# Performance work log

Measured on AMD Instinct MI355X. Metric: run time of the kernel, lower is better.

The kernel has to match this reference:

```python
import jax
import jax.numpy as jnp
from jax import lax

D_MODEL = 1024
BATCH = 8
SEQ = 4096
DEPTH = 4

GRID_W = 64
CTX_LEN = 256
EPS = 1e-6

GLA_HEADS = 4
GLA_DK = 64
GLA_DV = 128
GLA_QK = GLA_HEADS * GLA_DK
GLA_V = GLA_HEADS * GLA_DV
GLA_RANK = 16
GLA_TAU = 16.0
GLA_CHUNK = 64

FNET_GROUPS = 4
FNET_GD = 64
FNET_W = FNET_GROUPS * FNET_GD

RG_HEADS = 4
RG_HD = 64
RG_W = RG_HEADS * RG_HD
RG_C = 8.0
CONV_W = 4
CONV_LEFT = 1

MIX_W = GLA_V + FNET_W + RG_W
D_FF = -(-8 * D_MODEL // (3 * 256)) * 256

OFF_K = GLA_QK
OFF_V = OFF_K + GLA_QK
OFF_DEC = OFF_V + GLA_V
OFF_OG = OFF_DEC + 2 * GLA_RANK
OFF_F = OFF_OG + GLA_V
OFF_RX = OFF_F + FNET_W
OFF_RG = OFF_RX + RG_W
N_IN = OFF_RG + RG_W
IN_SPLITS = (OFF_K, OFF_V, OFF_DEC, OFF_OG, OFF_F, OFF_RX, OFF_RG)


def rmsnorm(x, g):
    xf = x.astype(jnp.float32)
    y = xf * lax.rsqrt(jnp.mean(xf * xf, axis=-1, keepdims=True) + EPS)
    return (y * g.astype(jnp.float32)).astype(x.dtype)


def modulate(h, shift, scale):
    return h * (1 + scale) + shift


def rev(t):
    return jnp.flip(t, axis=1)


def swiglu(h, w_gate, w_up, w_down):
    return (jax.nn.silu(h @ w_gate) * (h @ w_up)) @ w_down


def gla_prepare(z_q, z_k, z_v, z_dec, w_dec, b_dec):
    B, T, _ = z_q.shape
    f32 = jnp.float32
    q = z_q.astype(f32).reshape(B, T, GLA_HEADS, GLA_DK) * (GLA_DK ** -0.5)
    k = z_k.astype(f32).reshape(B, T, GLA_HEADS, GLA_DK)
    v = z_v.astype(f32).reshape(B, T, GLA_HEADS, GLA_DV)
    lr = z_dec.astype(f32).reshape(B, T, 2, GLA_RANK)
    logit = jnp.einsum('btdr,drk->btdk', lr, w_dec.astype(f32)) + b_dec.astype(f32)
    log_a = (jax.nn.log_sigmoid(logit) / GLA_TAU).reshape(B, T, 2, GLA_HEADS, GLA_DK)
    return q, k, v, log_a[:, :, 0], log_a[:, :, 1]


def gla_scan(q, k, v, log_a, s0):
    B, T, H, _ = q.shape
    N = T // GLA_CHUNK

    def chunks(t):
        return t.reshape(B, N, GLA_CHUNK, H, t.shape[-1]).transpose(1, 0, 3, 2, 4)

    qc, kc, vc, gc = chunks(q), chunks(k), chunks(v), chunks(log_a)
    b = jnp.cumsum(gc, axis=3)
    b_last = b[:, :, :, -1:, :]
    q_t = qc * jnp.exp(b)
    k_t = kc * jnp.exp(-b)
    k_end = kc * jnp.exp(b_last - b)
    mask = jnp.tril(jnp.ones((GLA_CHUNK, GLA_CHUNK), dtype=bool))
    attn = jnp.where(mask, jnp.einsum('nbhik,nbhjk->nbhij', q_t, k_t), 0.0)
    o_intra = jnp.einsum('nbhij,nbhjv->nbhiv', attn, vc)

    def step(s, inp):
        q_n, k_n, v_n, d_n = inp
        o_n = jnp.einsum('bhik,bhkv->bhiv', q_n, s)
        s_new = s * d_n[:, :, 0, :, None] + jnp.einsum('bhjk,bhjv->bhkv', k_n, v_n)
        return s_new, o_n

    s_fin, o_inter = lax.scan(step, s0, (q_t, k_end, vc, jnp.exp(b_last)))
    o = (o_intra + o_inter).transpose(1, 0, 3, 2, 4).reshape(B, T, H, v.shape[-1])
    return o, s_fin


def gla_final_state(k, v, log_a):
    b = jnp.cumsum(log_a, axis=1)
    w = jnp.exp(b[:, -1:] - b)
    return jnp.einsum('bthk,bthv->bhkv', k * w, v)


def gla_norm_gate(o, z_og, g_gla):
    B, T = o.shape[:2]
    o = o * lax.rsqrt(jnp.mean(o * o, axis=-1, keepdims=True) + EPS) * g_gla.astype(jnp.float32)
    return o.reshape(B, T, GLA_V) * jax.nn.silu(z_og.astype(jnp.float32))


def fourier_mix(z_f):
    B, T, _ = z_f.shape
    fg = z_f.astype(jnp.float32).reshape(B, T, FNET_GROUPS, FNET_GD)
    y = jnp.fft.fft2(fg, axes=(1, 3), norm='ortho').real
    return y.reshape(B, T, FNET_W)


def short_conv(u, w, b):
    L = u.shape[2]
    up = jnp.pad(u, ((0, 0), (0, 0), (CONV_LEFT, CONV_W - 1 - CONV_LEFT), (0, 0)))
    w = w.astype(jnp.float32)
    out = b.astype(jnp.float32)
    for j in range(CONV_W):
        out = out + up[:, :, j:j + L] * w[j]
    return out


def rglru_coeffs(u, w_a, b_a, w_x, b_x, lam):
    B, T, _ = u.shape
    f32 = jnp.float32
    uh = u.reshape(B, T, RG_HEADS, RG_HD)
    r = jax.nn.sigmoid(jnp.einsum('bthi,hij->bthj', uh, w_a.astype(f32)).reshape(B, T, RG_W) + b_a.astype(f32))
    i = jax.nn.sigmoid(jnp.einsum('bthi,hij->bthj', uh, w_x.astype(f32)).reshape(B, T, RG_W) + b_x.astype(f32))
    log_a = -RG_C * r * jax.nn.softplus(-lam.astype(f32))
    return jnp.exp(log_a), jnp.sqrt(-jnp.expm1(2.0 * log_a)) * (i * u)


def _lin_combine(left, right):
    a_l, b_l = left
    a_r, b_r = right
    return a_l * a_r, a_r * b_l + b_r


def linear_scan(a, bx, h0):
    bx = bx.at[:, 0].add(a[:, 0] * h0)
    return lax.associative_scan(_lin_combine, (a, bx), axis=1)[1]


def rglru_bidir(u, w_rg_a, b_rg_a, w_rg_x, b_rg_x, rg_lam, h0_f, h0_b):
    a_f, bx_f = rglru_coeffs(u, w_rg_a[0], b_rg_a[0], w_rg_x[0], b_rg_x[0], rg_lam[0])
    a_b, bx_b = rglru_coeffs(u, w_rg_a[1], b_rg_a[1], w_rg_x[1], b_rg_x[1], rg_lam[1])
    h_f = linear_scan(a_f, bx_f, h0_f)
    h_b_rev = linear_scan(rev(a_b), rev(bx_b), h0_b)
    return h_f, h_b_rev


def combine_groups(o_gla, z_og, g_gla, z_f, h_rg, z_rg):
    y_gla = gla_norm_gate(o_gla, z_og, g_gla)
    y_f = fourier_mix(z_f)
    y_rg = h_rg * jax.nn.gelu(z_rg.astype(jnp.float32))
    return jnp.concatenate([y_gla, y_f, y_rg], axis=-1).astype(z_og.dtype)


def context_mixer(zc, w_dec, b_dec, g_gla, w_conv, b_conv, w_rg_a, b_rg_a, w_rg_x, b_rg_x, rg_lam, with_output):
    z_q, z_k, z_v, z_dec, z_og, z_f, z_rx, z_rg = jnp.split(zc, IN_SPLITS, axis=-1)
    B = zc.shape[0]
    q, k, v, la_f, la_b = gla_prepare(z_q, z_k, z_v, z_dec, w_dec, b_dec)
    u = short_conv(z_rx.astype(jnp.float32)[:, None], w_conv, b_conv)[:, 0]
    zeros_h = jnp.zeros((B, RG_W), jnp.float32)
    h_f, h_b_rev = rglru_bidir(u, w_rg_a, b_rg_a, w_rg_x, b_rg_x, rg_lam, zeros_h, zeros_h)
    if not with_output:
        states = (gla_final_state(k, v, la_f), gla_final_state(rev(k), rev(v), rev(la_b)),
                  h_f[:, -1], h_b_rev[:, -1])
        return states, None
    s0 = jnp.zeros((B, GLA_HEADS, GLA_DK, GLA_DV), jnp.float32)
    o_f, s_f = gla_scan(q, k, v, la_f, s0)
    o_b_rev, s_b = gla_scan(rev(q), rev(k), rev(v), rev(la_b), s0)
    y = combine_groups(o_f + rev(o_b_rev), z_og, g_gla, z_f, h_f + rev(h_b_rev), z_rg)
    return (s_f, s_b, h_f[:, -1], h_b_rev[:, -1]), y


def latent_mixer(zl, states, w_dec, b_dec, g_gla, w_conv, b_conv, w_rg_a, b_rg_a, w_rg_x, b_rg_x, rg_lam):
    z_q, z_k, z_v, z_dec, z_og, z_f, z_rx, z_rg = jnp.split(zl, IN_SPLITS, axis=-1)
    B, T, _ = zl.shape
    rows = T // GRID_W
    s_f, s_b, hf0, hb0 = states
    q, k, v, la_f, la_b = gla_prepare(z_q, z_k, z_v, z_dec, w_dec, b_dec)
    o_f, _ = gla_scan(q, k, v, la_f, s_f)
    o_b_rev, _ = gla_scan(rev(q), rev(k), rev(v), rev(la_b), s_b)
    u = short_conv(z_rx.astype(jnp.float32).reshape(B, rows, GRID_W, RG_W), w_conv, b_conv).reshape(B, T, RG_W)
    h_f, h_b_rev = rglru_bidir(u, w_rg_a, b_rg_a, w_rg_x, b_rg_x, rg_lam, hf0, hb0)
    return combine_groups(o_f + rev(o_b_rev), z_og, g_gla, z_f, h_f + rev(h_b_rev), z_rg)


def setup_inputs(seed: int = 0) -> dict:
    key = jax.random.key(seed)
    ks = jax.random.split(key, 26)
    D = D_MODEL

    def nrm(k, shape, s):
        return jax.random.normal(k, shape, jnp.float32) * s

    u = jax.random.uniform(ks[19], (DEPTH, 2, RG_W), jnp.float32, 0.9, 0.999)
    p = u ** (1.0 / RG_C)
    rg_lam = jnp.log(p) - jnp.log1p(-p)
    return {
        'x': nrm(ks[0], (BATCH, SEQ, D), 1.0),
        'c': nrm(ks[1], (BATCH, D), 1.0),
        'ctx': nrm(ks[2], (BATCH, CTX_LEN, D), 1.0),
        'c_ctx': nrm(ks[3], (D,), 1.0),
        'w_ada': nrm(ks[4], (DEPTH, D, 6 * D), D ** -0.5),
        'b_ada': nrm(ks[5], (DEPTH, 6 * D), 0.01),
        'g_pre_mix': 1.0 + nrm(ks[6], (DEPTH, D), 0.05),
        'g_post_mix': 1.0 + nrm(ks[7], (DEPTH, D), 0.05),
        'g_pre_ffn': 1.0 + nrm(ks[8], (DEPTH, D), 0.05),
        'g_post_ffn': 1.0 + nrm(ks[9], (DEPTH, D), 0.05),
        'w_in': nrm(ks[10], (DEPTH, D, N_IN), D ** -0.5),
        'w_dec': nrm(ks[11], (DEPTH, 2, GLA_RANK, GLA_QK), GLA_RANK ** -0.5),
        'b_dec': nrm(ks[12], (DEPTH, 2, GLA_QK), 0.1),
        'g_gla': 1.0 + nrm(ks[13], (DEPTH, GLA_DV), 0.05),
        'w_conv': nrm(ks[14], (DEPTH, CONV_W, RG_W), CONV_W ** -0.5),
        'b_conv': nrm(ks[15], (DEPTH, RG_W), 0.01),
        'w_rg_a': nrm(ks[16], (DEPTH, 2, RG_HEADS, RG_HD, RG_HD), RG_HD ** -0.5),
        'b_rg_a': nrm(ks[17], (DEPTH, 2, RG_W), 0.01),
        'w_rg_x': nrm(ks[18], (DEPTH, 2, RG_HEADS, RG_HD, RG_HD), RG_HD ** -0.5),
        'b_rg_x': nrm(ks[20], (DEPTH, 2, RG_W), 0.01),
        'rg_lam': rg_lam,
        'w_out': nrm(ks[21], (DEPTH, MIX_W, D), MIX_W ** -0.5),
        'w_ffn_gate': nrm(ks[22], (DEPTH, D, D_FF), D ** -0.5),
        'w_ffn_up': nrm(ks[23], (DEPTH, D, D_FF), D ** -0.5),
        'w_ffn_down': nrm(ks[24], (DEPTH, D_FF, D), D_FF ** -0.5),
    }


def reference(x, c, ctx, c_ctx, w_ada, b_ada, g_pre_mix, g_post_mix, g_pre_ffn, g_post_ffn,
              w_in, w_dec, b_dec, g_gla, w_conv, b_conv, w_rg_a, b_rg_a, w_rg_x, b_rg_x,
              rg_lam, w_out, w_ffn_gate, w_ffn_up, w_ffn_down):
    silu_c = jax.nn.silu(c)
    silu_cc = jax.nn.silu(c_ctx)
    h_ctx = ctx
    for l in range(DEPTH):
        last = l == DEPTH - 1
        mod = (silu_c @ w_ada[l] + b_ada[l])[:, None, :]
        mod_c = silu_cc @ w_ada[l] + b_ada[l]
        sh1, sc1, gt1, sh2, sc2, gt2 = jnp.split(mod, 6, axis=-1)
        csh1, csc1, cgt1, csh2, csc2, cgt2 = jnp.split(mod_c, 6, axis=-1)

        hc = modulate(rmsnorm(h_ctx, g_pre_mix[l]), csh1, csc1)
        states, yc = context_mixer(hc @ w_in[l], w_dec[l], b_dec[l], g_gla[l], w_conv[l], b_conv[l],
                                   w_rg_a[l], b_rg_a[l], w_rg_x[l], b_rg_x[l], rg_lam[l],
                                   with_output=not last)
        hl = modulate(rmsnorm(x, g_pre_mix[l]), sh1, sc1)
        yl = latent_mixer(hl @ w_in[l], states, w_dec[l], b_dec[l], g_gla[l], w_conv[l], b_conv[l],
                          w_rg_a[l], b_rg_a[l], w_rg_x[l], b_rg_x[l], rg_lam[l])
        x = x + gt1 * rmsnorm(yl @ w_out[l], g_post_mix[l])

        hf = modulate(rmsnorm(x, g_pre_ffn[l]), sh2, sc2)
        x = x + gt2 * rmsnorm(swiglu(hf, w_ffn_gate[l], w_ffn_up[l], w_ffn_down[l]), g_post_ffn[l])

# ... rest of the reference not shown
```

## Files before the change

### kernel.hip

```cpp
#include <hip/hip_runtime.h>
#include <hip/hip_cooperative_groups.h>
#include <cstdio>
#include <cstdint>
namespace cg = cooperative_groups;
namespace pg8 {
#define PG8_LAS __attribute__((address_space(3)))
typedef unsigned short bf16_t;
typedef short bf16x8 __attribute__((ext_vector_type(8)));
typedef float f32x4 __attribute__((ext_vector_type(4)));
typedef unsigned u32x4 __attribute__((ext_vector_type(4)));
constexpr int BM = 256, BK = 64, HALF = 128, HTB = HALF * BK * 2  , STAGE_BYTES = 8 * HTB, NXCD = 8, WGM = 8;

__host__ __device__ __forceinline__ int lds_byte(int r, int c) { const int st = (r >> 4) * 2 + (c >> 5), rr = r & 15, cc = c & 31, ob = rr * 64 + cc * 2; return st * 1024 + (ob ^ (((ob >> 9) & 1) << 5)); }
__host__ __device__ __forceinline__ void stage_rc(int b, int& R, int& C) { const int st = b / 1024, sb = b % 1024, swz = sb ^ (((sb >> 9) & 1) << 5); R = (st >> 1) * 16 + swz / 64; C = (st & 1) * 32 + (swz % 64) / 2; }
__host__ __device__ __forceinline__ int perm32(int rho) { const int n = rho >> 4, i = rho & 15; return 8 * (i >> 2) + 4 * n + (i & 3); }

struct Unit { int pm, pn; };
struct Gemm { const bf16_t* A; const bf16_t* Bt; int M, N, K; };

struct StaticOrder {
    int nM, nN, nwg, G, c;
    __host__ __device__ void init(int M, int N, int G_, int c_) { nM = M / BM; nN = N / BM; nwg = nM * nN; G = G_; c = c_; }
    __host__ __device__ bool next(int i, Unit& u) const {
        const long L = (long)i * G + c; if (L >= nwg) return false;
// ... 188 lines not shown
constexpr float EPS = 1e-6f;
constexpr int NTHREADS = 512, NWAVES = 8;
constexpr int LDS_BYTES = 147456 + 256;
constexpr int MISC_OFF = 147456;
constexpr int TAB_OFF = 147456 - 34816;

constexpr size_t MiB = 1u << 20;
constexpr size_t WS_WIN = 0, WS_WOUT = 20 * MiB, WS_WGU = 28 * MiB, WS_WDN = 72 * MiB, WS_MOD = 94 * MiB, WS_WRG = 95 * MiB, WS_DEC = 96 * MiB,
                 WS_RGS = 98 * MiB, WS_HST = 101 * MiB, WS_XC = 103 * MiB, WS_HY = 111 * MiB, WS_A = 179 * MiB, WS_B = 366 * MiB, WS_FZ = 434 * MiB, WS_END = 502 * MiB, WS_CTL = 510 * MiB, CTL_BYTES = 16384;

struct Params { const float* in[25]; float* out; unsigned char* ws; int ph_lo, ph_hi; };
enum { I_X = 0, I_C, I_CTX, I_CCTX, I_WADA, I_BADA, I_GPREMIX, I_GPOSTMIX, I_GPREFFN, I_GPOSTFFN, I_WIN, I_WDEC, I_BDEC, I_GGLA, I_WCONV, I_BCONV,
       I_WRGA, I_BRGA, I_WRGX, I_BRGX, I_RGLAM, I_WOUT, I_WGATE, I_WUP, I_WDOWN };

__device__ __forceinline__ int tid_opaque() { int t = threadIdx.x; asm volatile("" : "+v"(t)); return t; }
__device__ __forceinline__ unsigned f2bf(float f) { unsigned u = __builtin_bit_cast(unsigned, f); return (u + 0x7fffu + ((u >> 16) & 1u)) >> 16; }
__device__ __forceinline__ unsigned pk2(float lo, float hi) { return f2bf(lo) | (f2bf(hi) << 16); }
__device__ __forceinline__ float bflo(unsigned w) { return __builtin_bit_cast(float, w << 16); }
__device__ __forceinline__ float bfhi(unsigned w) { return __builtin_bit_cast(float, w & 0xffff0000u); }
__device__ __forceinline__ float bf1(unsigned short h) { return __builtin_bit_cast(float, (unsigned)h << 16); }
#define BFE(v, i) (((i) & 1) ? bfhi((v)[(i) >> 1]) : bflo((v)[(i) >> 1]))
__device__ __forceinline__ float wave_sum(float v) {
#pragma unroll
    for (int o = 1; o < 64; o <<= 1) v += __shfl_xor(v, o);
    return v;
}
__device__ __forceinline__ float sigmoidf_(float x) { return __builtin_amdgcn_rcpf(1.f + __expf(-x)); }
__device__ __forceinline__ bf16x8 ldv(const LAS bf16_t* p) { return *(const LAS bf16x8*)p; }
__device__ __forceinline__ bf16x8 ldv(const bf16_t* p) { return *(const bf16x8*)p; }
template <class PA, class PB> __device__ __forceinline__ void mma64(f32x16& acc, PA a, PB b) {
#pragma unroll
    for (int k0 = 0; k0 < 64; k0 += 16) acc = __builtin_amdgcn_mfma_f32_32x32x16_bf16(ldv(a + k0), ldv(b + k0), acc, 0, 0, 0);
}
#define ACC_ROW(reg, hi) (((reg) & 3) + 8 * ((reg) >> 2) + 4 * (hi))
#define ZERO16 ((f32x16){0.f,0.f,0.f,0.f,0.f,0.f,0.f,0.f,0.f,0.f,0.f,0.f,0.f,0.f,0.f,0.f})

__device__ __forceinline__ void transpose_item(const float* W, int N, bf16_t* WT, int ldk, int k0, int n0, int drow0, LAS float* scr, int lane) {
#pragma unroll 8
    for (int i = 0; i < 32; ++i) { const int kk = 2 * i + (lane >> 5); scr[kk * 33 + (lane & 31)] = W[(size_t)(k0 + kk) * N + n0 + (lane & 31)]; }
    asm volatile("s_waitcnt lgkmcnt(0)" ::: "memory");
    const int c = lane & 7;
#pragma unroll
    for (int j = 0; j < 4; ++j) { const int n = (lane >> 3) + 8 * j; const LAS float* s = scr + (8 * c) * 33 + n;
        u32x4 o; o.x = pk2(s[0 * 33], s[1 * 33]); o.y = pk2(s[2 * 33], s[3 * 33]); o.z = pk2(s[4 * 33], s[5 * 33]); o.w = pk2(s[6 * 33], s[7 * 33]);
        *(u32x4*)(WT + (size_t)(drow0 + n) * ldk + k0 + 8 * c) = o; }
    asm volatile("s_waitcnt lgkmcnt(0)" ::: "memory");
}
// ... 42 lines not shown
            for (int k = 0; k < 128; ++k) { const float wv = w[(size_t)k * 6144];
                a0 += s[k] * wv; a1 += s[1024 + k] * wv; a2 += s[2048 + k] * wv; a3 += s[3072 + k] * wv; a4 += s[4096 + k] * wv;
                a5 += s[5120 + k] * wv; a6 += s[6144 + k] * wv; a7 += s[7168 + k] * wv; a8 += s[8192 + k] * wv; }
            LAS float* rp = red + kg * 576 + cc;
            rp[0] = a0; rp[64] = a1; rp[128] = a2; rp[192] = a3; rp[256] = a4; rp[320] = a5; rp[384] = a6; rp[448] = a7; rp[512] = a8;
            __syncthreads();
            for (int i = tid; i < 576; i += NTHREADS) { float sum = 0.f;
#pragma unroll
                for (int g = 0; g < 8; ++g) sum += red[g * 576 + i];
                const int r = i >> 6, c2 = i & 63; MOD[((size_t)l * 9 + r) * 6144 + cb * 64 + c2] = sum + p.in[I_BADA][l * 6144 + cb * 64 + c2]; }
            __syncthreads();
        }
    }
}

__device__ __forceinline__ void rows_phase(const Params& p, const bool HAS_T, int nrows, const float* xlat_src, const float* xctx_src, const float* T, const float* gpost, const float* modT, int gt_off,
                                           bool want_h, const float* gpre, const float* modH, int sh_off, int sc_off) {
    const int tid = tid_opaque(), lane = tid & 63, wave = tid >> 6;
    const int gw = blockIdx.x * NWAVES + wave, NGW = gridDim.x * NWAVES;
    float* xlat_dst = p.out; float* xctx_dst = (float*)(p.ws + WS_XC); bf16_t* H = (bf16_t*)(p.ws + WS_HY);
    for (int row = gw; row < nrows; row += NGW) {
        const bool isctx = row >= NLAT; const int mrow = isctx ? 8 : (row >> 12);
        const float* xs = isctx ? xctx_src + (size_t)(row - NLAT) * D : xlat_src + (size_t)row * D;
        f32x4 x[4];
#pragma unroll
        for (int j = 0; j < 4; ++j) x[j] = *(const f32x4*)(xs + 4 * lane + 256 * j);
        if (HAS_T) {
            f32x4 t[4]; float ss = 0.f;
#pragma unroll
            for (int j = 0; j < 4; ++j) { t[j] = *(const f32x4*)(T + (size_t)row * D + 4 * lane + 256 * j); ss += t[j].x * t[j].x + t[j].y * t[j].y + t[j].z * t[j].z + t[j].w * t[j].w; }
            const float rstd = rsqrtf(wave_sum(ss) * (1.f / D) + EPS);
            const float* mt = modT + (size_t)mrow * 6144 + gt_off;
            float* xd = isctx ? xctx_dst + (size_t)(row - NLAT) * D : xlat_dst + (size_t)row * D;
#pragma unroll
            for (int j = 0; j < 4; ++j) { const f32x4 g = *(const f32x4*)(gpost + 4 * lane + 256 * j), gt = *(const f32x4*)(mt + 4 * lane + 256 * j);
                x[j] = x[j] + gt * (t[j] * rstd * g); *(f32x4*)(xd + 4 * lane + 256 * j) = x[j]; }
        }
        if (want_h) {
            float ss = 0.f;
#pragma unroll
            for (int j = 0; j < 4; ++j) ss += x[j].x * x[j].x + x[j].y * x[j].y + x[j].z * x[j].z + x[j].w * x[j].w;
            const float rstd = rsqrtf(wave_sum(ss) * (1.f / D) + EPS);
            const float* mh = modH + (size_t)mrow * 6144;
#pragma unroll
            for (int j = 0; j < 4; ++j) { const f32x4 g = *(const f32x4*)(gpre + 4 * lane + 256 * j), sh = *(const f32x4*)(mh + sh_off + 4 * lane + 256 * j), sc = *(const f32x4*)(mh + sc_off + 4 * lane + 256 * j);
// ... 35 lines not shown
        SEG[(0 * 4 + tq) * 64 + k] = la[15];
    } else {
#pragma unroll
        for (int i = 14; i >= 0; --i) la[i] += la[i + 1];
        SEG[(1 * 4 + tq) * 64 + k] = la[0];
    }
    __syncthreads();
    float off = 0.f, tot = 0.f;
#pragma unroll
    for (int q = 0; q < 4; ++q) { const float sv = SEG[(d * 4 + q) * 64 + k]; tot += sv; if (d == 0 ? (q < tq) : (q > tq)) off += sv; }
#pragma unroll
    for (int i = 0; i < 16; ++i) CUM[(d * 64 + tq * 16 + i) * 64 + k] = la[i] + off;
    if (tq == 0) TOT[d * 64 + k] = tot;
    __syncthreads();
}
__device__ __forceinline__ void gla_vt(LAS bf16_t* VT, const u32x4& v0, const u32x4& v1, int tid) {
    const int t = tid >> 3, vq = tid & 7;
#pragma unroll
    for (int i = 0; i < 8; ++i) { VT[(vq * 16 + i) * 72 + t] = (bf16_t)((i & 1) ? (v0[i >> 1] >> 16) : (v0[i >> 1] & 0xffffu));
        VT[(vq * 16 + 8 + i) * 72 + t] = (bf16_t)((i & 1) ? (v1[i >> 1] >> 16) : (v1[i >> 1] & 0xffffu)); }
}
#define GLA_PHASE_CONSTS() \
    const int tid = tid_opaque(), lane = tid & 63, wave = tid >> 6, r = lane & 31, hi = lane >> 5; \
    const bf16_t* Z = (const bf16_t*)(p.ws + WS_A); \
    float w[16]; float bias; \
    { const int d = tid >> 8, k = tid & 63; \
      _Pragma("unroll") for (int rr = 0; rr < 16; ++rr) w[rr] = p.in[I_WDEC][(((size_t)l * 2 + d) * 16 + rr) * 256 + h * 64 + k]; \
      bias = p.in[I_BDEC][((size_t)l * 2 + d) * 256 + h * 64 + k]; }

__device__ __forceinline__ void gla_g1_loop(const Params& p, LAS unsigned char* L, int l, int j0, int G, int nitems) {
    if (j0 >= nitems) return;
    const int h = j0 & 3;
    GLA_PHASE_CONSTS();
    LAS float* CUM = (LAS float*)(L + G_CUM); LAS float* TOT = (LAS float*)(L + G_TOT);
    LAS bf16_t* KEF = (LAS bf16_t*)(L + G_T0); LAS bf16_t* KEB = (LAS bf16_t*)(L + G_T0 + 9216); LAS bf16_t* VT = (LAS bf16_t*)(L + G_T0 + 18432);
    GlaIn cur = gla_load<false>(Z, j0 >> 2, h, tid);
    for (int j = j0; j < nitems; j += G) {
        const int cid = j >> 2;
        GlaIn nxt = cur; if (j + G < nitems) nxt = gla_load<false>(Z, (j + G) >> 2, h, tid);
        gla_decays(L, cur.zdec, w, bias, tid);
        { const int t = tid >> 3, kq = tid & 7;
#pragma unroll
          for (int i = 0; i < 8; ++i) { const int k = kq * 8 + i; const float kval = BFE(cur.kv, i);
              KEF[k * 72 + t] = (bf16_t)f2bf(kval * __expf(TOT[k] - CUM[t * 64 + k]));
              KEB[k * 72 + t] = (bf16_t)f2bf(kval * __expf(TOT[64 + k] - CUM[(64 + t) * 64 + k])); } }
        gla_vt(VT, cur.vv0, cur.vv1, tid);
        __syncthreads();
        const int dvb = wave & 3, dkb = wave >> 2;
        f32x16 accf = ZERO16, accb = ZERO16;
        const LAS bf16_t* aF = KEF + (dkb * 32 + r) * 72 + 8 * hi; const LAS bf16_t* aB = KEB + (dkb * 32 + r) * 72 + 8 * hi; const LAS bf16_t* bV = VT + (dvb * 32 + r) * 72 + 8 * hi;
        mma64(accf, aF, bV); mma64(accb, aB, bV);
        bf16_t* US = (bf16_t*)(p.ws + WS_B);
        bf16_t* uf = US + ((size_t)((cid * 4 + h) * 2 + 0) * 128 + dvb * 32 + r) * 64 + dkb * 32 + 4 * hi;
        bf16_t* ub = US + ((size_t)((cid * 4 + h) * 2 + 1) * 128 + dvb * 32 + r) * 64 + dkb * 32 + 4 * hi;
#pragma unroll
        for (int g = 0; g < 4; ++g) { u32x2 o; o.x = pk2(accf[4 * g], accf[4 * g + 1]); o.y = pk2(accf[4 * g + 2], accf[4 * g + 3]); *(u32x2*)(uf + 8 * g) = o;
            o.x = pk2(accb[4 * g], accb[4 * g + 1]); o.y = pk2(accb[4 * g + 2], accb[4 * g + 3]); *(u32x2*)(ub + 8 * g) = o; }
        if (tid < 128) ((float*)(p.ws + WS_DEC))[(size_t)((cid * 4 + h) * 2 + (tid >> 6)) * 64 + (tid & 63)] = __expf(TOT[tid]);
        __syncthreads();
        cur = nxt;
    }
}

__device__ __forceinline__ void gla_g2(const Params& p, int item) {
    const int gid = item * NTHREADS + tid_opaque(), dk4 = gid & 15, dv = (gid >> 4) & 127, seq = gid >> 11, dir = seq & 1, h = (seq >> 1) & 3, b = seq >> 3;
    bf16_t* US = (bf16_t*)(p.ws + WS_B); const float* DEC = (const float*)(p.ws + WS_DEC);
    float s0 = 0.f, s1 = 0.f, s2 = 0.f, s3 = 0.f;
#pragma unroll 17
    for (int s = 0; s < 68; ++s) {
        const int cid = scan_cid(b, dir, s); const size_t tile = (size_t)((cid * 4 + h) * 2 + dir);
        u32x2* up = (u32x2*)(US + (tile * 128 + dv) * 64 + dk4 * 4);
        const u32x2 u = *up; const f32x4 d = *(const f32x4*)(DEC + tile * 64 + dk4 * 4);
        u32x2 o; o.x = pk2(s0, s1); o.y = pk2(s2, s3); *up = o;
        s0 = s0 * d.x + bflo(u.x); s1 = s1 * d.y + bfhi(u.x); s2 = s2 * d.z + bflo(u.y); s3 = s3 * d.w + bfhi(u.y);
    }
}

__device__ __forceinline__ void gla_g3_loop(const Params& p, LAS unsigned char* L, int l, int j0, int G, int nitems) {
    if (j0 >= nitems) return;
    const int h = j0 & 3;
    GLA_PHASE_CONSTS();
    LAS float* CUM = (LAS float*)(L + G_CUM);
    LAS bf16_t* QF = (LAS bf16_t*)(L + G_T0); LAS bf16_t* KF = (LAS bf16_t*)(L + G_T0 + 9216); LAS bf16_t* QB = (LAS bf16_t*)(L + G_T0 + 18432); LAS bf16_t* KB = (LAS bf16_t*)(L + G_T0 + 27648);
    LAS bf16_t* VT = (LAS bf16_t*)(L + G_T0 + 36864); LAS bf16_t* AF = (LAS bf16_t*)(L + G_T0 + 55296); LAS bf16_t* AB = (LAS bf16_t*)(L + G_T0 + 64512);
    LAS float* OST = (LAS float*)L;
    float gg[16];
#pragma unroll
    for (int i = 0; i < 16; ++i) gg[i] = p.in[I_GGLA][l * 128 + (tid & 7) * 16 + i];
    GlaIn cur = gla_load<true>(Z, j0 >> 2, h, tid);
    for (int j = j0; j < nitems; j += G) {
        const int cid = j >> 2, r0 = cid * 64;
        GlaIn nxt = cur; if (j + G < nitems) nxt = gla_load<true>(Z, (j + G) >> 2, h, tid);
        gla_decays(L, cur.zdec, w, bias, tid);
        { const int t = tid >> 3, kq = tid & 7;
          float qf[8], kf[8], qb[8], kb[8];
#pragma unroll
          for (int i = 0; i < 8; ++i) { const int k = kq * 8 + i; const float q = BFE(cur.qv, i) * 0.125f, kk = BFE(cur.kv, i), bw = CUM[t * 64 + k], cw = CUM[(64 + t) * 64 + k];
              qf[i] = q * __expf(bw); kf[i] = kk * __expf(-bw); qb[i] = q * __expf(cw); kb[i] = kk * __expf(-cw); }
          u32x4 o;
          o.x = pk2(qf[0], qf[1]); o.y = pk2(qf[2], qf[3]); o.z = pk2(qf[4], qf[5]); o.w = pk2(qf[6], qf[7]); *(LAS u32x4*)(QF + t * 72 + kq * 8) = o;
          o.x = pk2(kf[0], kf[1]); o.y = pk2(kf[2], kf[3]); o.z = pk2(kf[4], kf[5]); o.w = pk2(kf[6], kf[7]); *(LAS u32x4*)(KF + t * 72 + kq * 8) = o;
          o.x = pk2(qb[0], qb[1]); o.y = pk2(qb[2], qb[3]); o.z = pk2(qb[4], qb[5]); o.w = pk2(qb[6], qb[7]); *(LAS u32x4*)(QB + t * 72 + kq * 8) = o;
          o.x = pk2(kb[0], kb[1]); o.y = pk2(kb[2], kb[3]); o.z = pk2(kb[4], kb[5]); o.w = pk2(kb[6], kb[7]); *(LAS u32x4*)(KB + t * 72 + kq * 8) = o; }
        gla_vt(VT, cur.vv0, cur.vv1, tid);
        __syncthreads();
        {
          const int bw = wave >> 2, ib = wave & 1, jb = (wave >> 1) & 1;
          f32x16 acc = ZERO16;
          const bool live = bw ? (jb >= ib) : (jb <= ib);
          if (live) { if (bw) mma64(acc, QB + (ib * 32 + r) * 72 + 8 * hi, KB + (jb * 32 + r) * 72 + 8 * hi); else mma64(acc, QF + (ib * 32 + r) * 72 + 8 * hi, KF + (jb * 32 + r) * 72 + 8 * hi); }
          LAS bf16_t* AT = bw ? AB : AF; const int jj = jb * 32 + r;
#pragma unroll
          for (int reg = 0; reg < 16; ++reg) { const int i = ib * 32 + ACC_ROW(reg, hi); const bool keep = bw ? (jj >= i) : (jj <= i); AT[i * 72 + jj] = (bf16_t)f2bf(keep ? acc[reg] : 0.f); } }
        __syncthreads();
        const int tb = wave & 1, dvb = wave >> 1;
        f32x16 acc = ZERO16;
        { const bf16_t* US = (const bf16_t*)(p.ws + WS_B);
          const bf16_t* sF = US + ((size_t)((cid * 4 + h) * 2 + 0) * 128 + dvb * 32 + r) * 64 + 8 * hi; const bf16_t* sB = US + ((size_t)((cid * 4 + h) * 2 + 1) * 128 + dvb * 32 + r) * 64 + 8 * hi;
          mma64(acc, QF + (tb * 32 + r) * 72 + 8 * hi, sF); mma64(acc, QB + (tb * 32 + r) * 72 + 8 * hi, sB);
          const LAS bf16_t* bV = VT + (dvb * 32 + r) * 72 + 8 * hi;
          mma64(acc, AF + (tb * 32 + r) * 72 + 8 * hi, bV); mma64(acc, AB + (tb * 32 + r) * 72 + 8 * hi, bV); }
#pragma unroll
        for (int reg = 0; reg < 16; ++reg) OST[(tb * 32 + ACC_ROW(reg, hi)) * 132 + dvb * 32 + r] = acc[reg];
        __syncthreads();
        { const int t = tid >> 3, part = tid & 7; float o[16]; float ss = 0.f;
#pragma unroll
          for (int i = 0; i < 16; ++i) { o[i] = OST[t * 132 + part * 16 + i]; ss += o[i] * o[i]; }
          ss += __shfl_xor(ss, 1); ss += __shfl_xor(ss, 2); ss += __shfl_xor(ss, 4);
          const float rstd = rsqrtf(ss * (1.f / 128.f) + EPS);
          bf16_t* Y = (bf16_t*)(p.ws + WS_HY) + (size_t)(r0 + t) * D + h * 128 + part * 16;
          float y[16];
#pragma unroll
          for (int i = 0; i < 8; ++i) { const float z0 = BFE(cur.og0, i), z1 = BFE(cur.og1, i);
              y[i] = o[i] * rstd * gg[i] * (z0 * __builtin_amdgcn_rcpf(1.f + __expf(-z0))); y[8 + i] = o[8 + i] * rstd * gg[8 + i] * (z1 * __builtin_amdgcn_rcpf(1.f + __expf(-z1))); }
          u32x4 wv; wv.x = pk2(y[0], y[1]); wv.y = pk2(y[2], y[3]); wv.z = pk2(y[4], y[5]); wv.w = pk2(y[6], y[7]); *(u32x4*)Y = wv;
          wv.x = pk2(y[8], y[9]); wv.y = pk2(y[10], y[11]); wv.z = pk2(y[12], y[13]); wv.w = pk2(y[14], y[15]); *(u32x4*)(Y + 8) = wv; }
// ... 120 lines not shown
          mma64(zr, aC, bA); mma64(zr, aS, bB); mma64(z1, aC, bB); mma64(z2, aS, bA);
          const int ta = tab * 8 + it * 2 + set, m = mb * 32 + r;
#pragma unroll
          for (int reg = 0; reg < 16; ++reg) { const int ka = kab * 32 + ACC_ROW(reg, hi), idx = (ta * ka) & 4095; const float cs = COST[idx], sn = COST[(idx + 3072) & 4095];
              const float re = zr[reg], im = z1[reg] - z2[reg];
              bf16_t* o = FZ + ((((size_t)(b * 4 + g) * 64 + ta) * 64 + ka) * 2) * 64 + m;
              o[0] = (bf16_t)f2bf(re * cs + im * sn); o[64] = (bf16_t)f2bf(im * cs - re * sn); } }
    }
    __syncthreads();
}
__device__ __forceinline__ void fourier_f2(const Params& p, LAS unsigned char* L, int b, int g, int kap) {
    const int tid = tid_opaque(), lane = tid & 63, wave = tid >> 6, r = lane & 31, hi = lane >> 5;
    const bf16_t* FZ = (const bf16_t*)(p.ws + WS_FZ);
    const LAS bf16_t* CM = (const LAS bf16_t*)(L + TAB_OFF); const LAS bf16_t* SM = (const LAS bf16_t*)(L + TAB_OFF + 9216);
#pragma unroll
    for (int j = 0; j < 4; ++j) { const int piece = tid + NTHREADS * j, set = piece >> 10, pp = piece & 1023, ta = pp >> 4, ri = (pp >> 3) & 1, mq = pp & 7, ka = kap * 2 + set;
        const u32x4 v = *(const u32x4*)(FZ + ((((size_t)(b * 4 + g) * 64 + ta) * 64 + ka) * 2 + ri) * 64 + mq * 8);
        LAS bf16_t* ZT = (LAS bf16_t*)(L + set * 18432 + ri * 9216);
#pragma unroll
        for (int i = 0; i < 8; ++i) ZT[(mq * 8 + i) * 72 + ta] = (bf16_t)((i & 1) ? (v[i >> 1] >> 16) : (v[i >> 1] & 0xffffu)); }
    __syncthreads();
    { const int set = wave >> 2, wl = wave & 3, kbb = wl & 1, mb = wl >> 1, ka = kap * 2 + set;
      const LAS bf16_t* ZR = (const LAS bf16_t*)(L + set * 18432); const LAS bf16_t* ZI = ZR + 4608;
      f32x16 acc = ZERO16;
      mma64(acc, CM + (kbb * 32 + r) * 72 + 8 * hi, ZR + (mb * 32 + r) * 72 + 8 * hi); mma64(acc, SM + (kbb * 32 + r) * 72 + 8 * hi, ZI + (mb * 32 + r) * 72 + 8 * hi);
      bf16_t* Y = (bf16_t*)(p.ws + WS_HY);
#pragma unroll
      for (int reg = 0; reg < 16; ++reg) { const int kb = kbb * 32 + ACC_ROW(reg, hi); Y[(size_t)(b * 4096 + ka + 64 * kb) * D + 512 + g * 64 + mb * 32 + r] = (bf16_t)f2bf(acc[reg] * (1.f / 512.f)); } }
    __syncthreads();
}
__device__ __forceinline__ void fourier_ctx(const Params& p, LAS unsigned char* L, int b, int g, int mq) {
    const int tid = tid_opaque();
    const bf16_t* Z = (const bf16_t*)(p.ws + WS_A);
    LAS bf16_t* XC = (LAS bf16_t*)L; LAS float* AC = (LAS float*)(L + 32768); LAS float* BC = (LAS float*)(L + 49152); const LAS float* COST = (const LAS float*)(L + TAB_OFF + 18432);
#pragma unroll
    for (int j = 0; j < 4; ++j) { const int piece = tid + NTHREADS * j, t = piece >> 3, cq = piece & 7;
        *(LAS u32x4*)(XC + t * 64 + cq * 8) = *(const u32x4*)(Z + (size_t)(NLAT + b * 256 + t) * NIN + OFF_F + g * 64 + cq * 8); }
    __syncthreads();
    const int mi = tid & 15, m = mq * 16 + mi, t0 = tid >> 4;
    for (int j = 0; j < 8; ++j) { const int t = t0 + 32 * j; float a = 0.f, bi = 0.f;
// ... 95 lines not shown
    const float* MOD = (const float*)(ws + WS_MOD);
    const int G = gridDim.x, bx = blockIdx.x;
    for (int ph = p.ph_lo; ph < p.ph_hi; ++ph) {
        if (ph == 0) { phase_prologue(p, L); if (PROBE_DUP & 64) { __syncthreads(); phase_prologue(p, L); } }
        else if (ph != 1) {
            const int l = (ph - 2) / 9, sub = (ph - 2) % 9; const bool last = (l == DEPTH - 1);
            const int mrows = last ? NLAT : MROWS, nchunk = last ? 512 : NCHUNK;
            const float* modl = MOD + (size_t)l * 9 * 6144;
            const float* xlat = (l == 0) ? p.in[I_X] : p.out; const float* xctx = (l == 0) ? p.in[I_CTX] : (const float*)(ws + WS_XC);
            const int dupbit = (sub == 0) ? 1 : (sub == 4) ? 2 : (sub == 6) ? 4 : (sub == 7) ? 8 : (sub == 1) ? 16 : (sub == 3) ? 32 : 0;
            for (int rep = 0; rep < ((PROBE_DUP & dupbit) ? 2 : 1); ++rep)
            switch (sub) {
            case 0: { pg8::Gemm g{(const bf16_t*)(ws + WS_HY), (const bf16_t*)(ws + WS_WIN) + (size_t)l * NINP * D, MROWS, NINP, D}; pg8::StaticOrder S; S.init(MROWS, NINP, G, bx);
                      pg8::EpiBf16N E{(bf16_t*)(ws + WS_A), NIN, NIN}; pg8::gemm_phase<pg8::EpiBf16N, pg8::StaticOrder, true, true>(L, g, S, E); } break;
            case 1: { fourier_tables(L);
                      for (int j = bx; j < 256; j += G) fourier_f1(p, L, j >> 5, (j >> 3) & 3, j & 7);
                      if (!last) for (int j = (bx + 128) % G; j < 128; j += G) fourier_ctx(p, L, j >> 4, (j >> 2) & 3, j & 3);
                      gla_g1_loop(p, L, l, bx, G, NCHUNK * 4);
                      rg_loop<false>(p, L, l, (bx + 128) % G, G, NCHUNK * 4); } break;
            case 2: { fourier_tables(L);
                      for (int j = bx; j < 256; j += G) gla_g2(p, j);
                      for (int j = bx; j < 8; j += G) rg_r2(p, j);
                      for (int j = bx; j < 1024; j += G) fourier_f2(p, L, j >> 7, (j >> 5) & 3, j & 31); } break;
            case 3: { const int nG = nchunk * 4;
                      gla_g3_loop(p, L, l, bx, G, nG);
                      rg_loop<true>(p, L, l, (bx + 128) % G, G, nG); } break;
            case 4: { pg8::Gemm g{(const bf16_t*)(ws + WS_HY), (const bf16_t*)(ws + WS_WOUT) + (size_t)l * D * D, mrows, D, D}; pg8::StaticOrder S; S.init(mrows, D, G, bx);
                      pg8::EpiF32 E{(float*)(ws + WS_B), D}; pg8::gemm_phase<pg8::EpiF32, pg8::StaticOrder, true, true>(L, g, S, E); } break;
            case 5: break;
            case 6: { pg8::Gemm g{(const bf16_t*)(ws + WS_HY), (const bf16_t*)(ws + WS_WGU) + (size_t)l * 2 * DFF * D, mrows, 2 * DFF, D}; pg8::StaticOrder S; S.init(mrows, 2 * DFF, G, bx);
                      pg8::EpiSwiGLU E{(bf16_t*)(ws + WS_A), DFF}; pg8::gemm_phase<pg8::EpiSwiGLU, pg8::StaticOrder, true, true>(L, g, S, E); } break;
            case 7: { pg8::Gemm g{(const bf16_t*)(ws + WS_A), (const bf16_t*)(ws + WS_WDN) + (size_t)l * D * DFF, mrows, D, DFF}; pg8::StaticOrder S; S.init(mrows, D, G, bx);
                      pg8::EpiF32 E{(float*)(ws + WS_B), D}; pg8::gemm_phase<pg8::EpiF32, pg8::StaticOrder, true, true>(L, g, S, E); } break;
            default: break;
            }
        }
        {
            const int l = (ph < 2) ? 0 : (ph - 2) / 9, sub = (ph < 2) ? -1 : (ph - 2) % 9; const bool last = (l == DEPTH - 1);
            if (ph == 1 || sub == 5 || sub == 8) {
                const bool has_t = (ph != 1), r2 = (sub == 8);
                const float* modl = MOD + (size_t)l * 9 * 6144;
                const float* xlat = (l == 0 && !r2) ? p.in[I_X] : p.out; const float* xctx = (l == 0 && !r2) ? p.in[I_CTX] : (const float*)(ws + WS_XC);
                const int lh = r2 ? (last ? l : l + 1) : l;
                rows_phase(p, has_t, (last && has_t) ? NLAT : MROWS, xlat, xctx, (const float*)(ws + WS_B), p.in[r2 ? I_GPOSTFFN : I_GPOSTMIX] + l * D, modl, r2 ? 5120 : 2048,
                           !(r2 && last), p.in[(sub == 5) ? I_GPREFFN : I_GPREMIX] + lh * D, MOD + (size_t)lh * 9 * 6144, (sub == 5) ? 3072 : 0, (sub == 5) ? 4096 : 1024);
            }
        }
        if (ph + 1 < p.ph_hi) { if (ph == 0) grid.sync(); else xcd_barrier(xbar); }
    }
}

#ifndef MK_SPLIT
#define MK_SPLIT 0
#endif
extern "C" void kernel_launch(void* const* d_in, const int* in_sizes, int n_in, void* d_out, int out_size, void* d_ws, size_t ws_size, hipStream_t stream) {
    static int grid = 0;
    if (grid == 0) {
        int dev = 0, cus = 0, per_cu = 0;
        if (n_in != 25 || ws_size < WS_CTL + CTL_BYTES) { fprintf(stderr, "kernel_launch: unexpected inputs (n_in %d, ws %zu)\n", n_in, ws_size); grid = -1; return; }
        hipGetDevice(&dev); hipDeviceGetAttribute(&cus, hipDeviceAttributeMultiprocessorCount, dev);
        if (hipFuncSetAttribute((const void*)mega_fwd, hipFuncAttributeMaxDynamicSharedMemorySize, LDS_BYTES) != hipSuccess) fprintf(stderr, "kernel_launch: hipFuncSetAttribute failed\n");
        if (hipOccupancyMaxActiveBlocksPerMultiprocessor(&per_cu, (const void*)mega_fwd, NTHREADS, LDS_BYTES) != hipSuccess || per_cu < 1) { fprintf(stderr, "kernel_launch: occupancy query gave %d\n", per_cu); per_cu = 1; }
        (void)hipGetLastError();
// ... 17 lines not shown
```

Before: 6.550 ms.

## Use LDS transpose reads, bf16 GEMM outputs, hardware bf16 packing, batched scan loads

Replaces the software round-to-nearest bf16 packing with the compiler's vector bf16 conversion. The GLA and Fourier staging now write tiles in natural layout, and the transposed MFMA operands come from ds_read_tr16_b64, replacing scalar per-element transposed LDS stores. The out-projection and FFN-down GEMMs write bf16 instead of fp32, halving traffic into the rows phase at some precision cost. The GLA inter-chunk scan preloads 17 steps of state and decay before the dependent updates, to hide memory latency. It also adds PROBE_DUP-gated duplicate loops and barriers for timing experiments.

```diff
diff --git a/kernel.hip b/kernel.hip
--- a/kernel.hip
+++ b/kernel.hip
@@ -226,8 +226,10 @@
        I_WRGA, I_BRGA, I_WRGX, I_BRGX, I_RGLAM, I_WOUT, I_WGATE, I_WUP, I_WDOWN };
 
 __device__ __forceinline__ int tid_opaque() { int t = threadIdx.x; asm volatile("" : "+v"(t)); return t; }
-__device__ __forceinline__ unsigned f2bf(float f) { unsigned u = __builtin_bit_cast(unsigned, f); return (u + 0x7fffu + ((u >> 16) & 1u)) >> 16; }
-__device__ __forceinline__ unsigned pk2(float lo, float hi) { return f2bf(lo) | (f2bf(hi) << 16); }
+typedef __bf16 bf16x2_t __attribute__((ext_vector_type(2)));
+typedef float f32x2_t __attribute__((ext_vector_type(2)));
+__device__ __forceinline__ unsigned pk2(float lo, float hi) { const f32x2_t v = {lo, hi}; const bf16x2_t b = __builtin_convertvector(v, bf16x2_t); return __builtin_bit_cast(unsigned, b); }
+__device__ __forceinline__ unsigned f2bf(float f) { return pk2(f, 0.f) & 0xffffu; }
 __device__ __forceinline__ float bflo(unsigned w) { return __builtin_bit_cast(float, w << 16); }
 __device__ __forceinline__ float bfhi(unsigned w) { return __builtin_bit_cast(float, w & 0xffff0000u); }
 __device__ __forceinline__ float bf1(unsigned short h) { return __builtin_bit_cast(float, (unsigned)h << 16); }
@@ -243,6 +245,22 @@
 template <class PA, class PB> __device__ __forceinline__ void mma64(f32x16& acc, PA a, PB b) {
 #pragma unroll
     for (int k0 = 0; k0 < 64; k0 += 16) acc = __builtin_amdgcn_mfma_f32_32x32x16_bf16(ldv(a + k0), ldv(b + k0), acc, 0, 0, 0);
+}
+typedef short v4i16_t __attribute__((ext_vector_type(4)));
+__device__ __forceinline__ bf16x8 ldtr(const LAS bf16_t* tile, int ld, int k0, int n0, int lane) {
+    const int i = lane & 15, hi = lane >> 5, gh = (lane >> 4) & 1;
+    const LAS bf16_t* q = tile + (k0 + 8 * hi + (i >> 2)) * ld + n0 + 16 * gh + 4 * (i & 3);
+    const v4i16_t a = __builtin_amdgcn_ds_read_tr16_b64_v4i16((LAS v4i16_t*)q);
+    const v4i16_t b = __builtin_amdgcn_ds_read_tr16_b64_v4i16((LAS v4i16_t*)(q + 4 * ld));
+    return (bf16x8){a[0], a[1], a[2], a[3], b[0], b[1], b[2], b[3]};
+}
+__device__ __forceinline__ void mma64_tt(f32x16& acc, const LAS bf16_t* ta, int lda, int m0, const LAS bf16_t* tb, int ldb, int n0, int lane) {
+#pragma unroll
+    for (int k0 = 0; k0 < 64; k0 += 16) acc = __builtin_amdgcn_mfma_f32_32x32x16_bf16(ldtr(ta, lda, k0, m0, lane), ldtr(tb, ldb, k0, n0, lane), acc, 0, 0, 0);
+}
+template <class PA> __device__ __forceinline__ void mma64_rt(f32x16& acc, PA a, const LAS bf16_t* tb, int ldb, int n0, int lane) {
+#pragma unroll
+    for (int k0 = 0; k0 < 64; k0 += 16) acc = __builtin_amdgcn_mfma_f32_32x32x16_bf16(ldv(a + k0), ldtr(tb, ldb, k0, n0, lane), acc, 0, 0, 0);
 }
 #define ACC_ROW(reg, hi) (((reg) & 3) + 8 * ((reg) >> 2) + 4 * (hi))
 #define ZERO16 ((f32x16){0.f,0.f,0.f,0.f,0.f,0.f,0.f,0.f,0.f,0.f,0.f,0.f,0.f,0.f,0.f,0.f})
@@ -315,7 +333,7 @@
     }
 }
 
-__device__ __forceinline__ void rows_phase(const Params& p, const bool HAS_T, int nrows, const float* xlat_src, const float* xctx_src, const float* T, const float* gpost, const float* modT, int gt_off,
+__device__ __forceinline__ void rows_phase(const Params& p, const bool HAS_T, int nrows, const float* xlat_src, const float* xctx_src, const bf16_t* T, const float* gpost, const float* modT, int gt_off,
                                            bool want_h, const float* gpre, const float* modH, int sh_off, int sc_off) {
     const int tid = tid_opaque(), lane = tid & 63, wave = tid >> 6;
     const int gw = blockIdx.x * NWAVES + wave, NGW = gridDim.x * NWAVES;
@@ -329,7 +347,7 @@
         if (HAS_T) {
             f32x4 t[4]; float ss = 0.f;
 #pragma unroll
-            for (int j = 0; j < 4; ++j) { t[j] = *(const f32x4*)(T + (size_t)row * D + 4 * lane + 256 * j); ss += t[j].x * t[j].x + t[j].y * t[j].y + t[j].z * t[j].z + t[j].w * t[j].w; }
+            for (int j = 0; j < 4; ++j) { const u32x2 tv = *(const u32x2*)(T + (size_t)row * D + 4 * lane + 256 * j); t[j] = (f32x4){bflo(tv.x), bfhi(tv.x), bflo(tv.y), bfhi(tv.y)}; ss += t[j].x * t[j].x + t[j].y * t[j].y + t[j].z * t[j].z + t[j].w * t[j].w; }
             const float rstd = rsqrtf(wave_sum(ss) * (1.f / D) + EPS);
             const float* mt = modT + (size_t)mrow * 6144 + gt_off;
             float* xd = isctx ? xctx_dst + (size_t)(row - NLAT) * D : xlat_dst + (size_t)row * D;
@@ -395,11 +413,9 @@
     if (tq == 0) TOT[d * 64 + k] = tot;
     __syncthreads();
 }
-__device__ __forceinline__ void gla_vt(LAS bf16_t* VT, const u32x4& v0, const u32x4& v1, int tid) {
+__device__ __forceinline__ void gla_vn(LAS bf16_t* VN, const u32x4& v0, const u32x4& v1, int tid) {
     const int t = tid >> 3, vq = tid & 7;
-#pragma unroll
-    for (int i = 0; i < 8; ++i) { VT[(vq * 16 + i) * 72 + t] = (bf16_t)((i & 1) ? (v0[i >> 1] >> 16) : (v0[i >> 1] & 0xffffu));
-        VT[(vq * 16 + 8 + i) * 72 + t] = (bf16_t)((i & 1) ? (v1[i >> 1] >> 16) : (v1[i >> 1] & 0xffffu)); }
+    *(LAS u32x4*)(VN + t * 160 + vq * 16) = v0; *(LAS u32x4*)(VN + t * 160 + vq * 16 + 8) = v1;
 }
 #define GLA_PHASE_CONSTS() \
     const int tid = tid_opaque(), lane = tid & 63, wave = tid >> 6, r = lane & 31, hi = lane >> 5; \
@@ -414,23 +430,23 @@
     const int h = j0 & 3;
     GLA_PHASE_CONSTS();
     LAS float* CUM = (LAS float*)(L + G_CUM); LAS float* TOT = (LAS float*)(L + G_TOT);
-    LAS bf16_t* KEF = (LAS bf16_t*)(L + G_T0); LAS bf16_t* KEB = (LAS bf16_t*)(L + G_T0 + 9216); LAS bf16_t* VT = (LAS bf16_t*)(L + G_T0 + 18432);
+    LAS bf16_t* KEF = (LAS bf16_t*)(L + G_T0); LAS bf16_t* KEB = (LAS bf16_t*)(L + G_T0 + 12288); LAS bf16_t* VN = (LAS bf16_t*)(L + G_T0 + 24576);
     GlaIn cur = gla_load<false>(Z, j0 >> 2, h, tid);
     for (int j = j0; j < nitems; j += G) {
         const int cid = j >> 2;
         GlaIn nxt = cur; if (j + G < nitems) nxt = gla_load<false>(Z, (j + G) >> 2, h, tid);
         gla_decays(L, cur.zdec, w, bias, tid);
-        { const int t = tid >> 3, kq = tid & 7;
+        { const int t = tid >> 3, kq = tid & 7; float ef[8], eb[8];
 #pragma unroll
           for (int i = 0; i < 8; ++i) { const int k = kq * 8 + i; const float kval = BFE(cur.kv, i);
-              KEF[k * 72 + t] = (bf16_t)f2bf(kval * __expf(TOT[k] - CUM[t * 64 + k]));
-              KEB[k * 72 + t] = (bf16_t)f2bf(kval * __expf(TOT[64 + k] - CUM[(64 + t) * 64 + k])); } }
-        gla_vt(VT, cur.vv0, cur.vv1, tid);
+              ef[i] = kval * __expf(TOT[k] - CUM[t * 64 + k]); eb[i] = kval * __expf(TOT[64 + k] - CUM[(64 + t) * 64 + k]); }
+          u32x4 o; o.x = pk2(ef[0], ef[1]); o.y = pk2(ef[2], ef[3]); o.z = pk2(ef[4], ef[5]); o.w = pk2(ef[6], ef[7]); *(LAS u32x4*)(KEF + t * 96 + kq * 8) = o;
+          o.x = pk2(eb[0], eb[1]); o.y = pk2(eb[2], eb[3]); o.z = pk2(eb[4], eb[5]); o.w = pk2(eb[6], eb[7]); *(LAS u32x4*)(KEB + t * 96 + kq * 8) = o; }
+        gla_vn(VN, cur.vv0, cur.vv1, tid);
         __syncthreads();
         const int dvb = wave & 3, dkb = wave >> 2;
         f32x16 accf = ZERO16, accb = ZERO16;
-        const LAS bf16_t* aF = KEF + (dkb * 32 + r) * 72 + 8 * hi; const LAS bf16_t* aB = KEB + (dkb * 32 + r) * 72 + 8 * hi; const LAS bf16_t* bV = VT + (dvb * 32 + r) * 72 + 8 * hi;
-        mma64(accf, aF, bV); mma64(accb, aB, bV);
+        mma64_tt(accf, KEF, 96, dkb * 32, VN, 160, dvb * 32, lane); mma64_tt(accb, KEB, 96, dkb * 32, VN, 160, dvb * 32, lane);
         bf16_t* US = (bf16_t*)(p.ws + WS_B);
         bf16_t* uf = US + ((size_t)((cid * 4 + h) * 2 + 0) * 128 + dvb * 32 + r) * 64 + dkb * 32 + 4 * hi;
         bf16_t* ub = US + ((size_t)((cid * 4 + h) * 2 + 1) * 128 + dvb * 32 + r) * 64 + dkb * 32 + 4 * hi;
@@ -447,13 +463,15 @@
     const int gid = item * NTHREADS + tid_opaque(), dk4 = gid & 15, dv = (gid >> 4) & 127, seq = gid >> 11, dir = seq & 1, h = (seq >> 1) & 3, b = seq >> 3;
     bf16_t* US = (bf16_t*)(p.ws + WS_B); const float* DEC = (const float*)(p.ws + WS_DEC);
     float s0 = 0.f, s1 = 0.f, s2 = 0.f, s3 = 0.f;
-#pragma unroll 17
-    for (int s = 0; s < 68; ++s) {
-        const int cid = scan_cid(b, dir, s); const size_t tile = (size_t)((cid * 4 + h) * 2 + dir);
-        u32x2* up = (u32x2*)(US + (tile * 128 + dv) * 64 + dk4 * 4);
-        const u32x2 u = *up; const f32x4 d = *(const f32x4*)(DEC + tile * 64 + dk4 * 4);
-        u32x2 o; o.x = pk2(s0, s1); o.y = pk2(s2, s3); *up = o;
-        s0 = s0 * d.x + bflo(u.x); s1 = s1 * d.y + bfhi(u.x); s2 = s2 * d.z + bflo(u.y); s3 = s3 * d.w + bfhi(u.y);
+    for (int sb = 0; sb < 68; sb += 17) {
+        u32x2 u[17]; f32x4 d[17];
+#pragma unroll
+        for (int i = 0; i < 17; ++i) { const int cid = scan_cid(b, dir, sb + i); const size_t tile = (size_t)((cid * 4 + h) * 2 + dir);
+            u[i] = *(const u32x2*)(US + (tile * 128 + dv) * 64 + dk4 * 4); d[i] = *(const f32x4*)(DEC + tile * 64 + dk4 * 4); }
+#pragma unroll
+        for (int i = 0; i < 17; ++i) { const int cid = scan_cid(b, dir, sb + i); const size_t tile = (size_t)((cid * 4 + h) * 2 + dir);
+            u32x2 o; o.x = pk2(s0, s1); o.y = pk2(s2, s3); *(u32x2*)(US + (tile * 128 + dv) * 64 + dk4 * 4) = o;
+            s0 = s0 * d[i].x + bflo(u[i].x); s1 = s1 * d[i].y + bfhi(u[i].x); s2 = s2 * d[i].z + bflo(u[i].y); s3 = s3 * d[i].w + bfhi(u[i].y); }
     }
 }
 
@@ -463,7 +481,7 @@
     GLA_PHASE_CONSTS();
     LAS float* CUM = (LAS float*)(L + G_CUM);
     LAS bf16_t* QF = (LAS bf16_t*)(L + G_T0); LAS bf16_t* KF = (LAS bf16_t*)(L + G_T0 + 9216); LAS bf16_t* QB = (LAS bf16_t*)(L + G_T0 + 18432); LAS bf16_t* KB = (LAS bf16_t*)(L + G_T0 + 27648);
-    LAS bf16_t* VT = (LAS bf16_t*)(L + G_T0 + 36864); LAS bf16_t* AF = (LAS bf16_t*)(L + G_T0 + 55296); LAS bf16_t* AB = (LAS bf16_t*)(L + G_T0 + 64512);
+    LAS bf16_t* VN = (LAS bf16_t*)(L + G_T0 + 36864); LAS bf16_t* AF = (LAS bf16_t*)(L + G_T0 + 57344); LAS bf16_t* AB = (LAS bf16_t*)(L + G_T0 + 66560);
     LAS float* OST = (LAS float*)L;
     float gg[16];
 #pragma unroll
@@ -483,7 +501,7 @@
           o.x = pk2(kf[0], kf[1]); o.y = pk2(kf[2], kf[3]); o.z = pk2(kf[4], kf[5]); o.w = pk2(kf[6], kf[7]); *(LAS u32x4*)(KF + t * 72 + kq * 8) = o;
           o.x = pk2(qb[0], qb[1]); o.y = pk2(qb[2], qb[3]); o.z = pk2(qb[4], qb[5]); o.w = pk2(qb[6], qb[7]); *(LAS u32x4*)(QB + t * 72 + kq * 8) = o;
           o.x = pk2(kb[0], kb[1]); o.y = pk2(kb[2], kb[3]); o.z = pk2(kb[4], kb[5]); o.w = pk2(kb[6], kb[7]); *(LAS u32x4*)(KB + t * 72 + kq * 8) = o; }
-        gla_vt(VT, cur.vv0, cur.vv1, tid);
+        gla_vn(VN, cur.vv0, cur.vv1, tid);
         __syncthreads();
         {
           const int bw = wave >> 2, ib = wave & 1, jb = (wave >> 1) & 1;
@@ -499,8 +517,7 @@
         { const bf16_t* US = (const bf16_t*)(p.ws + WS_B);
           const bf16_t* sF = US + ((size_t)((cid * 4 + h) * 2 + 0) * 128 + dvb * 32 + r) * 64 + 8 * hi; const bf16_t* sB = US + ((size_t)((cid * 4 + h) * 2 + 1) * 128 + dvb * 32 + r) * 64 + 8 * hi;
           mma64(acc, QF + (tb * 32 + r) * 72 + 8 * hi, sF); mma64(acc, QB + (tb * 32 + r) * 72 + 8 * hi, sB);
-          const LAS bf16_t* bV = VT + (dvb * 32 + r) * 72 + 8 * hi;
-          mma64(acc, AF + (tb * 32 + r) * 72 + 8 * hi, bV); mma64(acc, AB + (tb * 32 + r) * 72 + 8 * hi, bV); }
+          mma64_rt(acc, AF + (tb * 32 + r) * 72 + 8 * hi, VN, 160, dvb * 32, lane); mma64_rt(acc, AB + (tb * 32 + r) * 72 + 8 * hi, VN, 160, dvb * 32, lane); }
 #pragma unroll
         for (int reg = 0; reg < 16; ++reg) OST[(tb * 32 + ACC_ROW(reg, hi)) * 132 + dvb * 32 + r] = acc[reg];
         __syncthreads();
@@ -651,16 +668,13 @@
     const bf16_t* FZ = (const bf16_t*)(p.ws + WS_FZ);
     const LAS bf16_t* CM = (const LAS bf16_t*)(L + TAB_OFF); const LAS bf16_t* SM = (const LAS bf16_t*)(L + TAB_OFF + 9216);
 #pragma unroll
-    for (int j = 0; j < 4; ++j) { const int piece = tid + NTHREADS * j, set = piece >> 10, pp = piece & 1023, ta = pp >> 4, ri = (pp >> 3) & 1, mq = pp & 7, ka = kap * 2 + set;
-        const u32x4 v = *(const u32x4*)(FZ + ((((size_t)(b * 4 + g) * 64 + ta) * 64 + ka) * 2 + ri) * 64 + mq * 8);
-        LAS bf16_t* ZT = (LAS bf16_t*)(L + set * 18432 + ri * 9216);
-#pragma unroll
-        for (int i = 0; i < 8; ++i) ZT[(mq * 8 + i) * 72 + ta] = (bf16_t)((i & 1) ? (v[i >> 1] >> 16) : (v[i >> 1] & 0xffffu)); }
+    for (int j = 0; j < 4; ++j) { const int piece = tid + NTHREADS * j, set = piece >> 10, pp = piece & 1023, ta = pp >> 4, ch = pp & 15, ka = kap * 2 + set;
+        *(LAS u32x4*)((LAS bf16_t*)(L + set * 20480) + ta * 160 + ch * 8) = *(const u32x4*)(FZ + (((size_t)(b * 4 + g) * 64 + ta) * 64 + ka) * 128 + ch * 8); }
     __syncthreads();
     { const int set = wave >> 2, wl = wave & 3, kbb = wl & 1, mb = wl >> 1, ka = kap * 2 + set;
-      const LAS bf16_t* ZR = (const LAS bf16_t*)(L + set * 18432); const LAS bf16_t* ZI = ZR + 4608;
+      const LAS bf16_t* ZN = (const LAS bf16_t*)(L + set * 20480);
       f32x16 acc = ZERO16;
-      mma64(acc, CM + (kbb * 32 + r) * 72 + 8 * hi, ZR + (mb * 32 + r) * 72 + 8 * hi); mma64(acc, SM + (kbb * 32 + r) * 72 + 8 * hi, ZI + (mb * 32 + r) * 72 + 8 * hi);
+      mma64_rt(acc, CM + (kbb * 32 + r) * 72 + 8 * hi, ZN, 160, mb * 32, lane); mma64_rt(acc, SM + (kbb * 32 + r) * 72 + 8 * hi, ZN, 160, 64 + mb * 32, lane);
       bf16_t* Y = (bf16_t*)(p.ws + WS_HY);
 #pragma unroll
       for (int reg = 0; reg < 16; ++reg) { const int kb = kbb * 32 + ACC_ROW(reg, hi); Y[(size_t)(b * 4096 + ka + 64 * kb) * D + 512 + g * 64 + mb * 32 + r] = (bf16_t)f2bf(acc[reg] * (1.f / 512.f)); } }
@@ -786,24 +800,24 @@
             case 0: { pg8::Gemm g{(const bf16_t*)(ws + WS_HY), (const bf16_t*)(ws + WS_WIN) + (size_t)l * NINP * D, MROWS, NINP, D}; pg8::StaticOrder S; S.init(MROWS, NINP, G, bx);
                       pg8::EpiBf16N E{(bf16_t*)(ws + WS_A), NIN, NIN}; pg8::gemm_phase<pg8::EpiBf16N, pg8::StaticOrder, true, true>(L, g, S, E); } break;
             case 1: { fourier_tables(L);
-                      for (int j = bx; j < 256; j += G) fourier_f1(p, L, j >> 5, (j >> 3) & 3, j & 7);
+                      for (int rp = 0; rp < ((PROBE_DUP & 256) ? 2 : 1); ++rp) for (int j = bx; j < 256; j += G) fourier_f1(p, L, j >> 5, (j >> 3) & 3, j & 7);
                       if (!last) for (int j = (bx + 128) % G; j < 128; j += G) fourier_ctx(p, L, j >> 4, (j >> 2) & 3, j & 3);
-                      gla_g1_loop(p, L, l, bx, G, NCHUNK * 4);
-                      rg_loop<false>(p, L, l, (bx + 128) % G, G, NCHUNK * 4); } break;
+                      for (int rp = 0; rp < ((PROBE_DUP & 1024) ? 2 : 1); ++rp) gla_g1_loop(p, L, l, bx, G, NCHUNK * 4);
+                      for (int rp = 0; rp < ((PROBE_DUP & 2048) ? 2 : 1); ++rp) rg_loop<false>(p, L, l, (bx + 128) % G, G, NCHUNK * 4); } break;
             case 2: { fourier_tables(L);
                       for (int j = bx; j < 256; j += G) gla_g2(p, j);
                       for (int j = bx; j < 8; j += G) rg_r2(p, j);
                       for (int j = bx; j < 1024; j += G) fourier_f2(p, L, j >> 7, (j >> 5) & 3, j & 31); } break;
             case 3: { const int nG = nchunk * 4;
-                      gla_g3_loop(p, L, l, bx, G, nG);
-                      rg_loop<true>(p, L, l, (bx + 128) % G, G, nG); } break;
+                      for (int rp = 0; rp < ((PROBE_DUP & 4096) ? 2 : 1); ++rp) gla_g3_loop(p, L, l, bx, G, nG);
+                      for (int rp = 0; rp < ((PROBE_DUP & 8192) ? 2 : 1); ++rp) rg_loop<true>(p, L, l, (bx + 128) % G, G, nG); } break;
             case 4: { pg8::Gemm g{(const bf16_t*)(ws + WS_HY), (const bf16_t*)(ws + WS_WOUT) + (size_t)l * D * D, mrows, D, D}; pg8::StaticOrder S; S.init(mrows, D, G, bx);
-                      pg8::EpiF32 E{(float*)(ws + WS_B), D}; pg8::gemm_phase<pg8::EpiF32, pg8::StaticOrder, true, true>(L, g, S, E); } break;
+                      pg8::EpiBf16N E{(bf16_t*)(ws + WS_B), D, D}; pg8::gemm_phase<pg8::EpiBf16N, pg8::StaticOrder, true, true>(L, g, S, E); } break;
             case 5: break;
             case 6: { pg8::Gemm g{(const bf16_t*)(ws + WS_HY), (const bf16_t*)(ws + WS_WGU) + (size_t)l * 2 * DFF * D, mrows, 2 * DFF, D}; pg8::StaticOrder S; S.init(mrows, 2 * DFF, G, bx);
                       pg8::EpiSwiGLU E{(bf16_t*)(ws + WS_A), DFF}; pg8::gemm_phase<pg8::EpiSwiGLU, pg8::StaticOrder, true, true>(L, g, S, E); } break;
             case 7: { pg8::Gemm g{(const bf16_t*)(ws + WS_A), (const bf16_t*)(ws + WS_WDN) + (size_t)l * D * DFF, mrows, D, DFF}; pg8::StaticOrder S; S.init(mrows, D, G, bx);
-                      pg8::EpiF32 E{(float*)(ws + WS_B), D}; pg8::gemm_phase<pg8::EpiF32, pg8::StaticOrder, true, true>(L, g, S, E); } break;
+                      pg8::EpiBf16N E{(bf16_t*)(ws + WS_B), D, D}; pg8::gemm_phase<pg8::EpiBf16N, pg8::StaticOrder, true, true>(L, g, S, E); } break;
             default: break;
             }
         }
@@ -814,11 +828,11 @@
                 const float* modl = MOD + (size_t)l * 9 * 6144;
                 const float* xlat = (l == 0 && !r2) ? p.in[I_X] : p.out; const float* xctx = (l == 0 && !r2) ? p.in[I_CTX] : (const float*)(ws + WS_XC);
                 const int lh = r2 ? (last ? l : l + 1) : l;
-                rows_phase(p, has_t, (last && has_t) ? NLAT : MROWS, xlat, xctx, (const float*)(ws + WS_B), p.in[r2 ? I_GPOSTFFN : I_GPOSTMIX] + l * D, modl, r2 ? 5120 : 2048,
+                rows_phase(p, has_t, (last && has_t) ? NLAT : MROWS, xlat, xctx, (const bf16_t*)(ws + WS_B), p.in[r2 ? I_GPOSTFFN : I_GPOSTMIX] + l * D, modl, r2 ? 5120 : 2048,
                            !(r2 && last), p.in[(sub == 5) ? I_GPREFFN : I_GPREMIX] + lh * D, MOD + (size_t)lh * 9 * 6144, (sub == 5) ? 3072 : 0, (sub == 5) ? 4096 : 1024);
             }
         }
-        if (ph + 1 < p.ph_hi) { if (ph == 0) grid.sync(); else xcd_barrier(xbar); }
+        if (ph + 1 < p.ph_hi) { if (ph == 0) grid.sync(); else { xcd_barrier(xbar); if (PROBE_DUP & 128) xcd_barrier(xbar); } }
     }
 }
 
```

After: 6.174 ms. 5.7% less time.
